# Kernel optimization log

Hardware: AMD Instinct MI355X
Metric: run time of the kernel (lower is better)

## Reference

```python
import math
import jax, jax.numpy as jnp
from jax import lax
import numpy as np

D_MODEL = 1024
BATCH = 4
SEQ = 8192
DEPTH = 2

GRID_W = 64
CTX_LEN = 256
HEAD_DIM = 64
N_HEADS = D_MODEL // HEAD_DIM
HEADS_A = N_HEADS // 2
HEADS_B = N_HEADS - HEADS_A
GQA_GROUP = 4
KV_A = HEADS_A // GQA_GROUP
KV_B = HEADS_B // GQA_GROUP
WINDOW = 128
Q_BLOCK = 128
HEADS_C = D_MODEL // (2 * HEAD_DIM)
FFN_HIDDEN = ((8 * D_MODEL // 3 + 255) // 256) * 256
ROPE_THETA = 10000.0
EPS = 1e-6
NEG_INF = -1e30
N_EVEN = (DEPTH + 1) // 2
N_ODD = DEPTH // 2
EVEN_IN = (HEADS_A + 2 * KV_A + HEADS_B + 2 * KV_B) * HEAD_DIM
EVEN_OUT = (HEADS_A + HEADS_B) * HEAD_DIM
ODD_IN = 3 * 2 * HEADS_C * HEAD_DIM
ODD_OUT = HEADS_C * 2 * HEAD_DIM


def _rms(x, w):
    xf = x.astype(jnp.float32)
    y = xf * lax.rsqrt(jnp.mean(xf * xf, axis=-1, keepdims=True) + EPS)
    return (y * w.astype(jnp.float32)).astype(x.dtype)


def _axial_tables(rows):
    row = jnp.repeat(jnp.arange(rows, dtype=jnp.float32), GRID_W)
    col = jnp.tile(jnp.arange(GRID_W, dtype=jnp.float32), rows)
    n_freq = HEAD_DIM // 4
    inv = ROPE_THETA ** (-jnp.arange(n_freq, dtype=jnp.float32) / n_freq)
    ang = jnp.concatenate([row[:, None] * inv, col[:, None] * inv], axis=-1)
    return jnp.cos(ang), jnp.sin(ang)


def _rope(x, cos, sin):
    n = x.shape[1]
    bshape = (1, n) + (1,) * (x.ndim - 3) + (HEAD_DIM // 2,)
    c = cos.reshape(bshape).astype(x.dtype)
    s = sin.reshape(bshape).astype(x.dtype)
    xp = x.reshape(*x.shape[:-1], HEAD_DIM // 2, 2)
    x0, x1 = xp[..., 0], xp[..., 1]
    return jnp.stack([x0 * c - x1 * s, x0 * s + x1 * c], axis=-1).reshape(x.shape)


def _softmax(s, sink):
    if sink is None:
        return jax.nn.softmax(s, axis=-1)
    m = jnp.maximum(jnp.max(s, axis=-1, keepdims=True), sink)
    p = jnp.exp(s - m)
    return p / (jnp.sum(p, axis=-1, keepdims=True) + jnp.exp(sink - m))


def _to_blocks(q):
    b, n = q.shape[:2]
    return jnp.moveaxis(q.reshape(b, n // Q_BLOCK, Q_BLOCK, *q.shape[2:]), 1, 0)


def _from_blocks(o):
    o = jnp.moveaxis(o, 0, 1)
    return o.reshape(o.shape[0], o.shape[1] * o.shape[2], -1)


def _window_attend(q, k_lat, v_lat, k_ctx, v_ctx, sink):
    n = q.shape[1]
    n_ctx = k_ctx.shape[1]
    span = Q_BLOCK + 2 * WINDOW
    pad = ((0, 0), (WINDOW, WINDOW), (0, 0), (0, 0))
    k_pad = jnp.pad(k_lat, pad)
    v_pad = jnp.pad(v_lat, pad)
    scale = HEAD_DIM ** -0.5
    sink_b = sink.astype(jnp.float32)[None, :, :, None, None]

    def one_block(args):
        qb, i = args
        start = i * Q_BLOCK
        kw = lax.dynamic_slice_in_dim(k_pad, start, span, axis=1)
        vw = lax.dynamic_slice_in_dim(v_pad, start, span, axis=1)
        qpos = start + jnp.arange(Q_BLOCK)
        kpos = start - WINDOW + jnp.arange(span)
        ok = (jnp.abs(qpos[:, None] - kpos[None, :]) <= WINDOW) & (kpos[None, :] >= 0) & (kpos[None, :] < n)
        s_c = jnp.einsum('bqhgd,bkhd->bhgqk', qb, k_ctx).astype(jnp.float32) * scale
        s_w = jnp.einsum('bqhgd,bkhd->bhgqk', qb, kw).astype(jnp.float32) * scale
        s_w = jnp.where(ok, s_w, NEG_INF)
        p = _softmax(jnp.concatenate([s_c, s_w], axis=-1), sink_b).astype(v_lat.dtype)
        return (jnp.einsum('bhgqk,bkhd->bqhgd', p[..., :n_ctx], v_ctx)
                + jnp.einsum('bhgqk,bkhd->bqhgd', p[..., n_ctx:], vw))

    out = lax.map(one_block, (_to_blocks(q), jnp.arange(n // Q_BLOCK)))
    return _from_blocks(out)


def _dense_attend(q, k, v, sink):
    scale = HEAD_DIM ** -0.5
    sink_b = None if sink is None else sink.astype(jnp.float32)[None, :, :, None, None]

    def one_block(qb):
        s = jnp.einsum('bqhgd,bkhd->bhgqk', qb, k).astype(jnp.float32) * scale
        p = _softmax(s, sink_b).astype(v.dtype)
        return jnp.einsum('bhgqk,bkhd->bqhgd', p, v)

    return _from_blocks(lax.map(one_block, _to_blocks(q)))


def _diff_attend(q, k, v, lam):
    scale = HEAD_DIM ** -0.5

    def one_block(qb):
        s = jnp.einsum('bqhad,bkhad->bhaqk', qb, k).astype(jnp.float32) * scale
        p = jax.nn.softmax(s, axis=-1)
        a = (p[:, :, 0] - lam * p[:, :, 1]).astype(v.dtype)
        return jnp.einsum('bhqk,bkhe->bqhe', a, v)

    out = lax.map(one_block, _to_blocks(q))
    out = jnp.moveaxis(out, 0, 1)
    return out.reshape(out.shape[0], out.shape[1] * out.shape[2], *out.shape[3:])


def _even_mixer(hx, hc, w_in, w_out, qn_a, kn_a, qn_b, kn_b, sink_a, cos, sin, with_ctx):
    d = HEAD_DIM
    cuts = [int(v) for v in np.cumsum([HEADS_A * d, KV_A * d, KV_A * d, HEADS_B * d, KV_B * d])]

    def heads(p, use_rope):
        b, n = p.shape[:2]
        qa, ka, va, qb, kb, vb = jnp.split(p, cuts, axis=-1)
        qa = _rms(qa.reshape(b, n, HEADS_A, d), qn_a)
        ka = _rms(ka.reshape(b, n, KV_A, d), kn_a)
        qb = _rms(qb.reshape(b, n, HEADS_B, d), qn_b)
        kb = _rms(kb.reshape(b, n, KV_B, d), kn_b)
        if use_rope:
            qa, ka, qb, kb = _rope(qa, cos, sin), _rope(ka, cos, sin), _rope(qb, cos, sin), _rope(kb, cos, sin)
        return (qa.reshape(b, n, KV_A, GQA_GROUP, d), ka, va.reshape(b, n, KV_A, d),
                qb.reshape(b, n, KV_B, GQA_GROUP, d), kb, vb.reshape(b, n, KV_B, d))

    qa_x, ka_x, va_x, qb_x, kb_x, vb_x = heads(hx @ w_in, True)
    qa_c, ka_c, va_c, qb_c, kb_c, vb_c = heads(hc @ w_in, False)
    sink = sink_a.reshape(KV_A, GQA_GROUP)
    oa_x = _window_attend(qa_x, ka_x, va_x, ka_c, va_c, sink)
    ob_x = _dense_attend(qb_x, jnp.concatenate([kb_c, kb_x], axis=1),
                         jnp.concatenate([vb_c, vb_x], axis=1), None)
    out_x = jnp.concatenate([oa_x, ob_x], axis=-1) @ w_out
    out_c = None
    if with_ctx:
        oa_c = _dense_attend(qa_c, ka_c, va_c, sink)
        ob_c = _dense_attend(qb_c, kb_c, vb_c, None)
        out_c = jnp.concatenate([oa_c, ob_c], axis=-1) @ w_out
    return out_x, out_c


def _odd_mixer(hx, hc, w_in, w_out, qn, kn, lq1, lk1, lq2, lk2, subln_w, lam_init, cos, sin, with_ctx):
    d = HEAD_DIM
    qs = 2 * HEADS_C * d

    def heads(p, use_rope):
        b, n = p.shape[:2]
        q, k, v = jnp.split(p, [qs, 2 * qs], axis=-1)
        q = _rms(q.reshape(b, n, HEADS_C, 2, d), qn)
        k = _rms(k.reshape(b, n, HEADS_C, 2, d), kn)
        if use_rope:
            q, k = _rope(q, cos, sin), _rope(k, cos, sin)
        return q, k, v.reshape(b, n, HEADS_C, 2 * d)

    q_x, k_x, v_x = heads(hx @ w_in, True)
    q_c, k_c, v_c = heads(hc @ w_in, False)
    f32 = jnp.float32
    lam = (jnp.exp(jnp.sum(lq1.astype(f32) * lk1.astype(f32)))
           - jnp.exp(jnp.sum(lq2.astype(f32) * lk2.astype(f32))) + lam_init)

    def finish(o):
        o = _rms(o, subln_w) * (1.0 - lam_init)
        return o.reshape(o.shape[0], o.shape[1], -1) @ w_out

    o_x = _diff_attend(q_x, jnp.concatenate([k_c, k_x], axis=1), jnp.concatenate([v_c, v_x], axis=1), lam)
    out_x = finish(o_x)
    out_c = None
    if with_ctx:
        out_c = finish(_diff_attend(q_c, k_c, v_c, lam))
    return out_x, out_c


def _swiglu(h, w_in, w_out):
    gate, up = jnp.split(h @ w_in, 2, axis=-1)
    return (jax.nn.silu(gate) * up) @ w_out


def setup_inputs(seed: int = 0) -> dict:
    key = jax.random.key(seed)
    ks = jax.random.split(key, 26)
    f32 = jnp.float32

    def nrm(k, shape, s):
        return jax.random.normal(k, shape, f32) * s

    def gain(k, shape):
        return 1.0 + 0.02 * jax.random.normal(k, shape, f32)

    D, F, d = D_MODEL, FFN_HIDDEN, HEAD_DIM
    return {
        "x": nrm(ks[0], (BATCH, SEQ, D), 1.0),
        "c": nrm(ks[1], (BATCH, D), 1.0),
        "ctx": nrm(ks[2], (BATCH, CTX_LEN, D), 1.0),
        "c_ctx": nrm(ks[3], (D,), 1.0),
        "mod_w": nrm(ks[4], (DEPTH, D, 6 * D), 0.5 * D ** -0.5),
        "mod_b": nrm(ks[5], (DEPTH, 6 * D), 0.02),
        "norm_mix_w": gain(ks[6], (DEPTH, D)),
        "norm_ffn_w": gain(ks[7], (DEPTH, D)),
        "ev_w_in": nrm(ks[8], (N_EVEN, D, EVEN_IN), D ** -0.5),
        "ev_w_out": nrm(ks[9], (N_EVEN, EVEN_OUT, D), EVEN_OUT ** -0.5),
        "ev_qn_a": gain(ks[10], (N_EVEN, d)),
        "ev_kn_a": gain(ks[11], (N_EVEN, d)),
        "ev_qn_b": gain(ks[12], (N_EVEN, d)),
        "ev_kn_b": gain(ks[13], (N_EVEN, d)),
        "ev_sink_a": nrm(ks[14], (N_EVEN, HEADS_A), 0.5),
        "od_w_in": nrm(ks[15], (N_ODD, D, ODD_IN), D ** -0.5),
        "od_w_out": nrm(ks[16], (N_ODD, ODD_OUT, D), ODD_OUT ** -0.5),
        "od_qn": gain(ks[17], (N_ODD, d)),
        "od_kn": gain(ks[18], (N_ODD, d)),
        "od_lq1": nrm(ks[19], (N_ODD, d), 0.1),
        "od_lk1": nrm(ks[20], (N_ODD, d), 0.1),
        "od_lq2": nrm(ks[21], (N_ODD, d), 0.1),
        "od_lk2": nrm(ks[22], (N_ODD, d), 0.1),
        "od_subln": gain(ks[23], (N_ODD, 2 * d)),
        "ffn_w_in": nrm(ks[24], (DEPTH, D, 2 * F), D ** -0.5),
        "ffn_w_out": nrm(ks[25], (DEPTH, F, D), F ** -0.5),
    }


def reference(x, c, ctx, c_ctx, mod_w, mod_b, norm_mix_w, norm_ffn_w,
              ev_w_in, ev_w_out, ev_qn_a, ev_kn_a, ev_qn_b, ev_kn_b, ev_sink_a,
              od_w_in, od_w_out, od_qn, od_kn, od_lq1, od_lk1, od_lq2, od_lk2, od_subln,
              ffn_w_in, ffn_w_out):
    n_lat = x.shape[1]
    ROWS = n_lat // GRID_W
    cos, sin = _axial_tables(ROWS)
    s_c = jax.nn.silu(c)
    s_cc = jax.nn.silu(c_ctx)[None, :]
    for l in range(DEPTH):
        last = l == DEPTH - 1
        i = l // 2
        mx = (s_c @ mod_w[l] + mod_b[l])[:, None, :]
        mc = (s_cc @ mod_w[l] + mod_b[l])[:, None, :]
        shx1, scx1, gx1, shx2, scx2, gx2 = jnp.split(mx, 6, axis=-1)
        shc1, scc1, gc1, shc2, scc2, gc2 = jnp.split(mc, 6, axis=-1)
        hx = _rms(x, norm_mix_w[l]) * (1.0 + scx1) + shx1
        hc = _rms(ctx, norm_mix_w[l]) * (1.0 + scc1) + shc1
        if l % 2 == 0:
            ax, ac = _even_mixer(hx, hc, ev_w_in[i], ev_w_out[i], ev_qn_a[i], ev_kn_a[i],
                                 ev_qn_b[i], ev_kn_b[i], ev_sink_a[i], cos, sin, not last)
        else:
            lam_init = 0.8 - 0.6 * math.exp(-0.3 * l)
            ax, ac = _odd_mixer(hx, hc, od_w_in[i], od_w_out[i], od_qn[i], od_kn[i],
                                od_lq1[i], od_lk1[i], od_lq2[i], od_lk2[i], od_subln[i],
                                lam_init, cos, sin, not last)
        x = x + gx1 * ax
        x = x + gx2 * _swiglu(_rms(x, norm_ffn_w[l]) * (1.0 + scx2) + shx2, ffn_w_in[l], ffn_w_out[l])
        if not last:
            ctx = ctx + gc1 * ac
            ctx = ctx + gc2 * _swiglu(_rms(ctx, norm_ffn_w[l]) * (1.0 + scc2) + shc2, ffn_w_in[l], ffn_w_out[l])
    return x
```

## Files before the change

kernel.hip:

```cpp
#include <hip/hip_runtime.h>
#include <hip/hip_cooperative_groups.h>
#include <cstdio>
#include <cstdint>
template <int CTRL> __device__ __forceinline__ float dppf(float v) { return __builtin_bit_cast(float, __builtin_amdgcn_update_dpp(0, __builtin_bit_cast(int, v), CTRL, 0xf, 0xf, true)); }
__device__ __forceinline__ float xsum16(float v) { float a = v, b = v; asm volatile("s_nop 1\n\tv_permlane16_swap_b32 %0, %1" : "+v"(a), "+v"(b)); return a + b; }
__device__ __forceinline__ float xsum32(float v) { float a = v, b = v; asm volatile("s_nop 1\n\tv_permlane32_swap_b32 %0, %1" : "+v"(a), "+v"(b)); return a + b; }
__device__ __forceinline__ float xsum8(float v) { v += dppf<0xB1>(v); v += dppf<0x4E>(v); v += dppf<0x141>(v); return v; }
__device__ __forceinline__ float xsum64(float v) { v = xsum8(v); v += dppf<0x140>(v); v = xsum16(v); return xsum32(v); }
namespace pg8 {
#define PG8_LAS __attribute__((address_space(3)))
typedef unsigned short bf16_t;
typedef short bf16x8 __attribute__((ext_vector_type(8)));
typedef float f32x4 __attribute__((ext_vector_type(4)));
typedef unsigned u32x4 __attribute__((ext_vector_type(4)));
constexpr int BM = 256, BK = 64, HALF = 128, HTB = HALF * BK * 2  , STAGE_BYTES = 8 * HTB, NXCD = 8, WGM = 8;

__host__ __device__ __forceinline__ int lds_byte(int r, int c) { const int st = (r >> 4) * 2 + (c >> 5), rr = r & 15, cc = c & 31, ob = rr * 64 + cc * 2; return st * 1024 + (ob ^ (((ob >> 9) & 1) << 5)); }
__host__ __device__ __forceinline__ void stage_rc(int b, int& R, int& C) { const int st = b / 1024, sb = b % 1024, swz = sb ^ (((sb >> 9) & 1) << 5); R = (st >> 1) * 16 + swz / 64; C = (st & 1) * 32 + (swz % 64) / 2; }
__host__ __device__ __forceinline__ int perm32(int rho) { const int n = rho >> 4, i = rho & 15; return 8 * (i >> 2) + 4 * n + (i & 3); }

struct Unit { int pm, pn; };
struct Gemm { const bf16_t* A; const bf16_t* Bt; int M, N, K; };

struct StaticOrder {
// ... 480 lines not shown
  const unsigned lds0=(unsigned)(uintptr_t)shm;
  float*wsf=(float*)(shm+WS_)+wid*64;
  const bf16*ksrc=Kh+(long)lane*PK+wid*8;
  const bf16*vsrc=Vh+(long)(16*(wid&3)+(lane>>2))*PV+(wid>>2)*32+(lane&3)*8;
  #define TROW(t) (64*(t)+((MODE==1&&(t)>=4)?(q0-128):0))
  const unsigned kdst=lds0+LDS_K+wid*1024, vdst=lds0+LDS_V+wid*1024;
  #define DMA_K(t,slot) glds16(ksrc+(long)TROW(t)*PK,(unsigned)__builtin_amdgcn_readfirstlane(kdst+(slot)))
  #define DMA_V(t,slot) do{ glds16(vsrc+(long)TROW(t)*PV,(unsigned)__builtin_amdgcn_readfirstlane(vdst+2*(slot))); glds16(vsrc+(long)TROW(t)*PV+64,(unsigned)__builtin_amdgcn_readfirstlane(vdst+2*(slot)+8192)); }while(0)
  const int vb0=(int)(lds0+LDS_V)+((lane>>4)&1)*32+(lane&3)*8+(4*hi+((lane&15)>>2))*64;
  const char*Kbase=shm+LDS_K; bf16x8 kf[8];
  const lds_cptr shm3=(lds_cptr)shm; const lds_cptr kp0=shm3+LDS_K+hi*1024+r32*16; const lds_cptr vp0=shm3+LDS_V+((lane>>4)&1)*32+(lane&3)*8+(4*hi+((lane&15)>>2))*64;
  DMA_K(0,0);DMA_V(0,0);DMA_K(1,SLOTB);
  bf16x8 qr[4];
  #pragma unroll
  for(int d0=0;d0<4;++d0)qr[d0]=*reinterpret_cast<const bf16x8*>(&Qw[(long)r32*PQ+d0*16+hi*8]);
  float mhat=0.f,l_reg=0.f;f32x16 o[4];o[0]=f32x16{};o[1]=f32x16{};o[2]=f32x16{};o[3]=f32x16{};const f32x16 negm=f32x16{};
  const int qrel=wid*QBLK+r32;
  #define CMASK(P0,P1,t) do{ if(MODE==1&&(t)>=4)wmask(P0,P1,(t),qrel,hi,q0);}while(0)
  bool resc=false;
  #define START(P0,P1) do{ const float rm=rowmax(P0,P1); resc=false; \
    { const float dl=rm; mhat=fadd_s(mhat,dl); \
      _Pragma("unroll") for(int r=0;r<16;++r){P0[r]=fsub_s(P0[r],dl);P1[r]=fsub_s(P1[r],dl);} } \
    _Pragma("unroll") for(int r=0;r<16;++r)P0[r]=__builtin_amdgcn_exp2f(P0[r]); }while(0)
  #define RESC() do{ if(resc){ asm volatile("s_waitcnt lgkmcnt(0)":::"memory"); \
      _Pragma("unroll") for(int d_=0;d_<4;++d_) _Pragma("unroll") for(int r=0;r<16;++r)o[d_][r]*=wsf[crow(r,hi)]; } }while(0)
  f32x16 pA0,pA1,pB0,pB1;
  int sl_prev=0,sl_cur=0,sl_next=SLOTB;
  #define ROT() do{sl_prev=sl_cur;sl_cur=sl_next;sl_next=(sl_next==(NSLOT-1)*SLOTB)?0:sl_next+SLOTB;}while(0)
  DMA_K(2,2*SLOTB);
  WAIT_BAR(4);
  qkt(pA0,pA1,Kbase,qr,negm,r32,hi);asm volatile("s_nop 15\n\ts_nop 7":"+v"(pA0),"+v"(pA1));
  START(pA0,pA1);
  _Pragma("unroll") for(int r=0;r<16;++r)pA1[r]=__builtin_amdgcn_exp2f(pA1[r]);
  WAIT_BAR(0);
  DMA_K(3,0);DMA_V(1,SLOTB);
  ROT();
  kload8(kf,kp0+sl_cur);
  WAIT_BAR(3);
  s16x4 vlo[8],vhi[8]; u32x4 pw0,pw1,pw2,pw3;
  #define PKW(P,B) cvtpk_s(P[B],P[B+1])
  #define PAF(k) __builtin_bit_cast(bf16x8,pw##k)
  #define VFR(i) (bf16x8){vlo[i][0],vlo[i][1],vlo[i][2],vlo[i][3],vhi[i][0],vhi[i][1],vhi[i][2],vhi[i][3]}
  #define PIN(x) asm volatile("":"+v"(x))
  #define MX3(a,b,c) __builtin_fmaxf(__builtin_fmaxf((a),(b)),(c))
  #define GAPA(MF,A0,A1,A2,A3,W0,W1,PW) do{ MF; sacc+=A0; sacc+=A1; sacc+=A2; sacc+=A3; PIN(sacc); W0; W1; PIN(PW); SBAR(); }while(0)
  #define EX(v) __builtin_amdgcn_exp2f(v)
  #define GAPB(MF,X,B) do{ MF; X[B]=EX(X[B]); X[B+1]=EX(X[B+1]); X[B+2]=EX(X[B+2]); X[B+3]=EX(X[B+3]); PIN(X); SBAR(); }while(0)
  #define VRD(i) do{ vlo[i]=vtr(vp_+(((i)>>2)*4096+((i)&3)*1024)); vhi[i]=vtr(vp_+(((i)>>2)*4096+((i)&3)*1024+512)); }while(0)
  #define VRD2(s) do{ vlo[s]=vtr(vp_+((((s)+8)>>2)*4096+((s)&3)*1024)); vhi[s]=vtr(vp_+((((s)+8)>>2)*4096+((s)&3)*1024+512)); SBAR(); }while(0)
  #define GAPB2(MF,X,B) do{ MF; X[B]=EX(X[B]); X[B+1]=EX(X[B+1]); PIN(X); SBAR(); }while(0)
  #define KRD(G,j) do{ if(G){ kload2(kf,kp0+sl_next,j); SBAR(); } }while(0)
  #define STEP(C0,C1,P0,P1,t,GK,GV,GL) do{ SBAR(); \
    const lds_cptr vp_=vp0+2*sl_prev; \
    VRD(0); SBAR(); float sacc=(P0[0]+P0[1]); \
    GAPA(C0=__builtin_amdgcn_mfma_f32_32x32x16_bf16(kf[0],qr[0],negm,0,0,0), P0[2],P0[3],P0[4],P0[5],     pw0[0]=PKW(P0,0), pw0[1]=PKW(P0,2), pw0); \
    VRD(4); SBAR(); GAPA(C1=__builtin_amdgcn_mfma_f32_32x32x16_bf16(kf[1],qr[0],negm,0,0,0), P0[6],P0[7],P0[8],P0[9],     pw0[2]=PKW(P0,4), pw0[3]=PKW(P0,6), pw0); \
    VRD(1); SBAR(); GAPA(C0=__builtin_amdgcn_mfma_f32_32x32x16_bf16(kf[2],qr[1],C0,0,0,0),   P0[10],P0[11],P0[12],P0[13], pw1[0]=PKW(P0,8), pw1[1]=PKW(P0,10), pw1); \
    VRD(5); SBAR(); GAPA(C1=__builtin_amdgcn_mfma_f32_32x32x16_bf16(kf[3],qr[1],C1,0,0,0),   P0[14],P0[15],P1[0],P1[1],   pw1[2]=PKW(P0,12),pw1[3]=PKW(P0,14), pw1); \
    VRD(2); SBAR(); GAPA(C0=__builtin_amdgcn_mfma_f32_32x32x16_bf16(kf[4],qr[2],C0,0,0,0),   P1[2],P1[3],P1[4],P1[5],     pw2[0]=PKW(P1,0), pw2[1]=PKW(P1,2), pw2); \
    VRD(6); SBAR(); GAPA(C1=__builtin_amdgcn_mfma_f32_32x32x16_bf16(kf[5],qr[2],C1,0,0,0),   P1[6],P1[7],P1[8],P1[9],     pw2[2]=PKW(P1,4), pw2[3]=PKW(P1,6), pw2); \
    VRD(3); SBAR(); GAPA(C0=__builtin_amdgcn_mfma_f32_32x32x16_bf16(kf[6],qr[3],C0,0,0,0),   P1[10],P1[11],P1[12],P1[13], pw3[0]=PKW(P1,8), pw3[1]=PKW(P1,10), pw3); \
    VRD(7); SBAR(); GAPA(C1=__builtin_amdgcn_mfma_f32_32x32x16_bf16(kf[7],qr[3],C1,0,0,0),   P1[14],P1[15],0.f,0.f,       pw3[2]=PKW(P1,12),pw3[3]=PKW(P1,14), pw3); \
    l_reg+=sacc; \
    if(GK){DMA_K((t)+3,sl_cur);} if(GV){DMA_V((t)+1,sl_next);} \
    CMASK(C0,C1,t); \
    { float a=MX3(C0[0],C0[1],C1[0]),b=MX3(C0[2],C0[3],C1[1]); a=MX3(a,C1[2],C1[3]); \
      _Pragma("unroll") for(int r=4;r<16;r+=4){a=MX3(a,C0[r],C0[r+1]);b=MX3(b,C0[r+2],C0[r+3]);a=MX3(a,C1[r],C1[r+1]);b=MX3(b,C1[r+2],C1[r+3]);} \
      float rm=__builtin_fmaxf(a,b); { auto rr=__builtin_amdgcn_permlane32_swap(__float_as_uint(rm),__float_as_uint(rm),false,false); rm=__builtin_fmaxf(__uint_as_float(rr[0]),__uint_as_float(rr[1])); } \
      resc=false; rm-=mhat; \
      if(__builtin_expect(__any(rm>(float)THRL),0)){ const float dl=__builtin_fmaxf(rm,0.f); mhat+=dl; \
        const float f=__builtin_amdgcn_exp2f(-dl); l_reg*=f; if(hi==0)wsf[r32]=f; resc=true; } \
      _Pragma("unroll") for(int r=0;r<16;++r){C0[r]-=mhat;C1[r]-=mhat;} } \
    SBAR(); \
    GAPB2(o[0]=__builtin_amdgcn_mfma_f32_32x32x16_bf16(PAF(0),VFR(0),o[0],0,0,0), C0,0); VRD2(0); \
    GAPB2(o[1]=__builtin_amdgcn_mfma_f32_32x32x16_bf16(PAF(0),VFR(4),o[1],0,0,0), C0,2); VRD2(4); \
    KRD(GL,0); GAPB2(o[0]=__builtin_amdgcn_mfma_f32_32x32x16_bf16(PAF(1),VFR(1),o[0],0,0,0), C0,4); VRD2(1); \
    KRD(GL,1); GAPB2(o[1]=__builtin_amdgcn_mfma_f32_32x32x16_bf16(PAF(1),VFR(5),o[1],0,0,0), C0,6); VRD2(5); \
    KRD(GL,2); GAPB2(o[0]=__builtin_amdgcn_mfma_f32_32x32x16_bf16(PAF(2),VFR(2),o[0],0,0,0), C0,8); VRD2(2); \
    KRD(GL,3); GAPB2(o[1]=__builtin_amdgcn_mfma_f32_32x32x16_bf16(PAF(2),VFR(6),o[1],0,0,0), C0,10); VRD2(6); \
    GAPB2(o[0]=__builtin_amdgcn_mfma_f32_32x32x16_bf16(PAF(3),VFR(3),o[0],0,0,0), C0,12); VRD2(3); \
    GAPB2(o[1]=__builtin_amdgcn_mfma_f32_32x32x16_bf16(PAF(3),VFR(7),o[1],0,0,0), C0,14); VRD2(7); \
    GAPB2(o[2]=__builtin_amdgcn_mfma_f32_32x32x16_bf16(PAF(0),VFR(0),o[2],0,0,0), C1,0); \
    GAPB2(o[3]=__builtin_amdgcn_mfma_f32_32x32x16_bf16(PAF(0),VFR(4),o[3],0,0,0), C1,2); \
    GAPB2(o[2]=__builtin_amdgcn_mfma_f32_32x32x16_bf16(PAF(1),VFR(1),o[2],0,0,0), C1,4); \
    GAPB2(o[3]=__builtin_amdgcn_mfma_f32_32x32x16_bf16(PAF(1),VFR(5),o[3],0,0,0), C1,6); \
    GAPB2(o[2]=__builtin_amdgcn_mfma_f32_32x32x16_bf16(PAF(2),VFR(2),o[2],0,0,0), C1,8); \
    GAPB2(o[3]=__builtin_amdgcn_mfma_f32_32x32x16_bf16(PAF(2),VFR(6),o[3],0,0,0), C1,10); \
    GAPB2(o[2]=__builtin_amdgcn_mfma_f32_32x32x16_bf16(PAF(3),VFR(3),o[2],0,0,0), C1,12); \
    GAPB2(o[3]=__builtin_amdgcn_mfma_f32_32x32x16_bf16(PAF(3),VFR(7),o[3],0,0,0), C1,14); \
    }while(0)
  int t=1;
  for(;t+5<NT;t+=2){
    STEP(pB0,pB1,pA0,pA1,t,true,true,true);     WAIT_BAR(3); RESC(); ROT();
    STEP(pA0,pA1,pB0,pB1,t+1,true,true,true);   WAIT_BAR(3); RESC(); ROT();
  }
  #define ENDW(tt) do{ if((tt)+3<NT){WAIT_BAR(3);} else if((tt)+2<NT){WAIT_BAR(2);} else {WAIT_BAR(0);} }while(0)
  for(;t+1<NT;t+=2){
    STEP(pB0,pB1,pA0,pA1,t,(t+3<NT),(t+1<NT),(t+1<NT));       ENDW(t);   RESC(); ROT();
    STEP(pA0,pA1,pB0,pB1,t+1,(t+4<NT),(t+2<NT),(t+2<NT));     ENDW(t+1); RESC(); ROT();
  }
  STEP(pB0,pB1,pA0,pA1,NT-1,false,false,false); RESC();
  { float sacc=pB0[0]+pB0[1]; _Pragma("unroll") for(int r=2;r<16;++r)sacc+=pB0[r]; _Pragma("unroll") for(int r=0;r<16;++r)sacc+=pB1[r]; l_reg+=sacc;
    pw0=(u32x4){PKW(pB0,0),PKW(pB0,2),PKW(pB0,4),PKW(pB0,6)};pw1=(u32x4){PKW(pB0,8),PKW(pB0,10),PKW(pB0,12),PKW(pB0,14)};pw2=(u32x4){PKW(pB1,0),PKW(pB1,2),PKW(pB1,4),PKW(pB1,6)};pw3=(u32x4){PKW(pB1,8),PKW(pB1,10),PKW(pB1,12),PKW(pB1,14)};
    SBAR(); pvw(o,vb0+2*sl_cur,PAF(0),PAF(1),PAF(2),PAF(3)); }
  #undef PKW
  #undef PAF
  #undef VFR
  #undef PIN
  #undef MX3
  #undef GAPA
  #undef GAPB
  #undef EX
  #undef VRD
  #undef VRD2
  #undef GAPB2
  #undef KRD
  #undef STEP
  #undef ENDW
  {auto rr=__builtin_amdgcn_permlane32_swap(__float_as_uint(l_reg),__float_as_uint(l_reg),false,false);l_reg=__uint_as_float(rr[0])+__uint_as_float(rr[1]);}
  l_reg+=__builtin_amdgcn_exp2f(sinkl2-mhat);
  if(hi==0)wsf[32+r32]=l_reg;asm volatile("s_waitcnt lgkmcnt(0)":::"memory");
  float rli[16];
  #pragma unroll
  for(int r=0;r<16;++r)rli[r]=__builtin_amdgcn_rcpf(wsf[32+crow(r,hi)]);
  bf16*Ow=Ou+(long)(wid*QBLK)*PO;
  { bf16*stg=(bf16*)(shm+OST_)+wid*2048;
    #pragma unroll
    for(int p=0;p<2;++p){
      #pragma unroll
      for(int r=0;r<16;++r){const int orow=crow(r,hi);
        #pragma unroll
        for(int d0=0;d0<2;++d0)stg[orow*64+d0*32+r32]=__float2bfloat16(o[2*p+d0][r]*rli[r]);}
      asm volatile("s_waitcnt lgkmcnt(0)":::"memory");
      #pragma unroll
      for(int i=0;i<4;++i){const int row=i*8+(lane>>3),ch=lane&7; const u32x4 v=*(const u32x4*)(stg+row*64+ch*8); ATTN_STORE16(Ow+(long)row*PO+p*64+ch*8,v);}
      asm volatile("s_waitcnt lgkmcnt(0)":::"memory"); } }
  asm volatile("s_waitcnt lgkmcnt(0)\n\ts_barrier":::"memory");
  #undef DMA_K
  #undef TROW
  #undef DMA_V
  #undef CMASK
  #undef START
  #undef RESC
  #undef ROT
}
#undef SBAR
#undef WAIT_BAR
}
namespace cg = cooperative_groups;
constexpr int NWAVES = 8;
constexpr int DM = 1024, NB = 4, NSEQ = 8192, NCTX = 256, RPB = 8448, MROWS = NB * RPB  , FFH = 2816;
constexpr int QKVP = 3072;
constexpr size_t MiB = 1u << 20;
constexpr size_t WS_MOD = 1 * MiB;
constexpr size_t WS_ROPE = 1 * MiB + 512 * 1024;
constexpr size_t WS_WIN0 = 2 * MiB, WS_WOUT0 = 5 * MiB, WS_WIN1 = 7 * MiB, WS_WOUT1 = 13 * MiB, WS_WF1 = 15 * MiB, WS_WF2 = 37 * MiB;
constexpr size_t WS_CTXS = 48 * MiB;
constexpr size_t WS_HN = 52 * MiB;
constexpr size_t WS_QKV = 118 * MiB;
constexpr size_t WS_O1 = 318 * MiB, WS_O2 = 384 * MiB;
constexpr size_t WS_END = 450 * MiB;
constexpr int LDS_BYTES = 147456;

#define LAS __attribute__((address_space(3)))
typedef unsigned short bf16;
typedef unsigned v4u __attribute__((ext_vector_type(4)));
typedef float f32x4 __attribute__((ext_vector_type(4)));
__device__ __forceinline__ unsigned f2bf(float f) { unsigned u = __builtin_bit_cast(unsigned, f); return (u + 0x7fffu + ((u >> 16) & 1u)) >> 16; }
__device__ __forceinline__ unsigned pk2(float lo, float hi) { return f2bf(lo) | (f2bf(hi) << 16); }
__device__ __forceinline__ float bf2f(unsigned short h) { return __builtin_bit_cast(float, (unsigned)h << 16); }
__device__ __forceinline__ float wave_sum(float v) { return xsum64(v); }
__device__ __forceinline__ float silu_f(float v) { return v / (1.0f + expf(-v)); }

struct Args { const float* in[26]; float* out; unsigned char* ws; };

__device__ __forceinline__ void transpose_item(const float* W, int K, int N, bf16* WT, int k0, int n0, int pr0, LAS float* scr, int lane) {
#pragma unroll 8
    for (int i = 0; i < 32; ++i) { const int kk = 2 * i + (lane >> 5); scr[kk * 33 + (lane & 31)] = W[(size_t)(k0 + kk) * N + n0 + (lane & 31)]; }
    asm volatile("s_waitcnt lgkmcnt(0)" ::: "memory");
    const int c = lane & 7;
#pragma unroll
    for (int j = 0; j < 4; ++j) { const int n = (lane >> 3) + 8 * j; const LAS float* s = scr + (8 * c) * 33 + n;
        v4u o; o.x = pk2(s[0 * 33], s[1 * 33]); o.y = pk2(s[2 * 33], s[3 * 33]); o.z = pk2(s[4 * 33], s[5 * 33]); o.w = pk2(s[6 * 33], s[7 * 33]);
        *(v4u*)(WT + (size_t)(pr0 + n) * K + k0 + 8 * c) = o; }
    asm volatile("s_waitcnt lgkmcnt(0)" ::: "memory");
}
template <int PMODE> __device__ __forceinline__ void transpose_matrix_item(const float* W, int K, int N, bf16* WT, int item, LAS float* scr, int lane) {
    const int nblk = N / 32, kb = item / nblk, nb = item % nblk, k0 = 64 * kb, n0 = 32 * nb;
    int pr0 = n0;
    if (PMODE == 1) { const int pn = n0 >> 8, r = n0 & 255, wc = r >> 6, bj = (r >> 5) & 1; pr0 = pn * 256 + bj * 128 + wc * 32; }
    if (PMODE == 2) { const int half = N / 2, bj = n0 >= half ? 1 : 0, c = n0 - bj * half, pn = c >> 7, q = c & 127; pr0 = pn * 256 + bj * 128 + q; }
    transpose_item(W, K, N, WT, k0, n0, pr0, scr, lane);
}

#ifndef PROBE_REP
#define PROBE_REP 0
#endif
#define PROBE_LOOP(cond) _Pragma("unroll 1") for (int rep_ = 0; rep_ < ((cond) ? 2 : 1); ++rep_)
struct SkipOrder {
    pg8::StaticOrder S; bool skip;
    __device__ void init(int N, bool skip_, int G, int c) { skip = skip_; S.init(skip_ ? NB * NSEQ : MROWS, N, G, c); }
    __device__ __forceinline__ bool next(int i, pg8::Unit& u) const { const bool ok = S.next(i, u); if (skip) u.pm += (u.pm >> 5) + 1; return ok; }
    __device__ __forceinline__ void a_ready(const pg8::Unit&) const {}
    __device__ __forceinline__ void done(const pg8::Unit&) const {}
};
typedef const __attribute__((address_space(4))) Args* KP;
__device__ __forceinline__ KP kargs() { KP p = (KP)__builtin_amdgcn_kernarg_segment_ptr(); asm volatile("" : "+s"(p)); return p; }
#define PH_PTRS \
    KP ka = kargs(); unsigned char* ws = ka->ws; (void)ws; \
    int bx = blockIdx.x; asm volatile("" : "+s"(bx)); const int G = gridDim.x; const int vcu = (G % 8 == 0) ? (bx % 8) * (G / 8) + bx / 8 : bx; const int gw = vcu * NWAVES + wave, NGW = G * NWAVES; (void)gw; (void)NGW; \
    float* MOD = (float*)(ws + WS_MOD); float* COS = (float*)(ws + WS_ROPE); float* SIN = COS + 128 * 16; (void)MOD; (void)COS; (void)SIN; \
    bf16* WIN0 = (bf16*)(ws + WS_WIN0); bf16* WOUT0 = (bf16*)(ws + WS_WOUT0); bf16* WIN1 = (bf16*)(ws + WS_WIN1); bf16* WOUT1 = (bf16*)(ws + WS_WOUT1); (void)WIN0; (void)WOUT0; (void)WIN1; (void)WOUT1; \
    bf16* WF1 = (bf16*)(ws + WS_WF1); bf16* WF2 = (bf16*)(ws + WS_WF2); (void)WF1; (void)WF2; \
    float* CTXS = (float*)(ws + WS_CTXS); bf16* HN = (bf16*)(ws + WS_HN); bf16* QKV = (bf16*)(ws + WS_QKV); bf16* HF = (bf16*)(ws + WS_QKV); (void)CTXS; (void)HN; (void)QKV; (void)HF; \
    bf16* O1 = (bf16*)(ws + WS_O1); bf16* O2 = (bf16*)(ws + WS_O2); (void)O1; (void)O2; \
    const float* x_in = ka->in[0]; const float* ctx_in = ka->in[2]; float* out = ka->out; (void)x_in; (void)ctx_in; (void)out; \
    const float* modl = MOD + (size_t)layer * 5 * 6144; (void)modl;

__global__ void __launch_bounds__(NWAVES * 64, 2) fwd_mega(Args args) {
    extern __shared__ __attribute__((aligned(16))) unsigned char lds[];
    cg::grid_group grid = cg::this_grid();
    LAS unsigned char* ldsl = (LAS unsigned char*)lds;
    const int wave = __builtin_amdgcn_readfirstlane(threadIdx.x >> 6);

    PROBE_LOOP(PROBE_REP == 1)
    {
        const int tid = threadIdx.x, lane = tid & 63; const int layer = 0; PH_PTRS
        LAS float* sS = (LAS float*)ldsl;
        LAS float* red = (LAS float*)(ldsl + 32768);
        for (int i = tid; i < 5 * 1024; i += NWAVES * 64) { const int r = i >> 10, k = i & 1023; const float v = r < 4 ? ka->in[1][r * 1024 + k] : ka->in[3][k]; sS[i] = silu_f(v); }
        __syncthreads();
        for (int task = bx; task < 192; task += G) {
            const int l = task / 96, n0 = (task % 96) * 64;
            const float* W = ka->in[4] + (size_t)l * 1024 * 6144 + n0 + lane;
            float a0 = 0.f, a1 = 0.f, a2 = 0.f, a3 = 0.f, a4 = 0.f;
            const int kb = wave * 128;
#pragma unroll 8
            for (int k = 0; k < 128; ++k) { const float wv = W[(size_t)(kb + k) * 6144];
                a0 += sS[kb + k] * wv; a1 += sS[1024 + kb + k] * wv; a2 += sS[2048 + kb + k] * wv; a3 += sS[3072 + kb + k] * wv; a4 += sS[4096 + kb + k] * wv; }
            red[(wave * 5 + 0) * 64 + lane] = a0; red[(wave * 5 + 1) * 64 + lane] = a1; red[(wave * 5 + 2) * 64 + lane] = a2; red[(wave * 5 + 3) * 64 + lane] = a3; red[(wave * 5 + 4) * 64 + lane] = a4;
            __syncthreads();
            if (tid < 320) { const int r = tid >> 6; float s = ka->in[5][l * 6144 + n0 + lane];
#pragma unroll
                for (int w8 = 0; w8 < 8; ++w8) s += red[(w8 * 5 + r) * 64 + lane];
                MOD[(size_t)(l * 5 + r) * 6144 + n0 + lane] = s; }
            __syncthreads();
        }
        { const int gt = bx * (NWAVES * 64) + tid;
          if (gt < 2048) { const int p = gt >> 4, f = gt & 15;
            const float inv = exp2f(-(float)f * (13.287712379549449f / 16.0f)); const float ang = (float)p * inv;
            const double xa = (double)ang; const double kq = rint(xa * 0.15915494309189535); const double r = xa - kq * 6.283185307179586476925;
            const double r2 = r * r; double sn = 0.0, cs = 0.0, ts = r, tc = 1.0;
            for (int i = 0; i < 16; ++i) { cs += tc; sn += ts; tc = -tc * r2 / (double)((2 * i + 1) * (2 * i + 2)); ts = -ts * r2 / (double)((2 * i + 2) * (2 * i + 3)); }
            COS[gt] = (float)cs; SIN[gt] = (float)sn; } }
        { v4u* pad = (v4u*)(QKV + (size_t)MROWS * QKVP); const int n16 = 128 * QKVP * 2 / 16;
          for (int i = bx * (NWAVES * 64) + tid; i < n16; i += G * NWAVES * 64) pad[i] = (v4u){0u, 0u, 0u, 0u}; }
        LAS float* scr = (LAS float*)(ldsl + wave * 16384);
        constexpr int I_IN0 = 16 * (1536 / 32), I_SQ = 16 * 32, I_IN1 = 16 * (3072 / 32), I_F1 = 16 * (2 * FFH / 32), I_F2 = (FFH / 64) * 32;
        constexpr int NITEMS = I_IN0 + I_SQ + I_IN1 + I_SQ + 2 * I_F1 + 2 * I_F2;
        for (int it = gw; it < NITEMS; it += NGW) {
            int r = it;
            if (r < I_IN0) { transpose_matrix_item<1>(ka->in[8], DM, 1536, WIN0, r, scr, lane); continue; } r -= I_IN0;
            if (r < I_SQ) { transpose_matrix_item<0>(ka->in[9], DM, DM, WOUT0, r, scr, lane); continue; } r -= I_SQ;
            if (r < I_IN1) { transpose_matrix_item<1>(ka->in[15], DM, 3072, WIN1, r, scr, lane); continue; } r -= I_IN1;
            if (r < I_SQ) { transpose_matrix_item<0>(ka->in[16], DM, DM, WOUT1, r, scr, lane); continue; } r -= I_SQ;
            if (r < 2 * I_F1) { const int l = r / I_F1; transpose_matrix_item<2>(ka->in[24] + (size_t)l * DM * 2 * FFH, DM, 2 * FFH, WF1 + (size_t)l * 2 * FFH * DM, r % I_F1, scr, lane); continue; } r -= 2 * I_F1;
            { const int l = r / I_F2; transpose_matrix_item<0>(ka->in[25] + (size_t)l * FFH * DM, FFH, DM, WF2 + (size_t)l * DM * FFH, r % I_F2, scr, lane); }
        }
    }
    grid.sync();

#pragma unroll 1
    for (int layer = 0; layer < 2; ++layer) {
#pragma unroll 1
        for (int which = 0; which < 2; ++which) {
            if (which == 1) {
            }
            PROBE_LOOP(PROBE_REP == 2)
            {
                int lane = threadIdx.x; asm volatile("" : "+v"(lane)); lane &= 63;
                PH_PTRS
                const float* nw = (which ? ka->in[7] : ka->in[6]) + layer * 1024;
                const bool first = (layer == 0 && which == 0);
                for (int R = gw * 4; R < MROWS; R += NGW * 4) {
                    const int b = R / RPB, t = R % RPB;
                    const float* src; const float* mv;
                    if (t < NCTX) { if (layer == 1 && which == 1) continue; src = (first ? ctx_in : CTXS) + ((size_t)b * NCTX + t) * DM; mv = modl + 4 * 6144; }
                    else { src = (first ? x_in : out) + ((size_t)b * NSEQ + (t - NCTX)) * DM; mv = modl + b * 6144; }
                    const float* shp = mv + (which ? 3 : 0) * DM; const float* scp = mv + (which ? 4 : 1) * DM;
                    f32x4 v[4][4]; float ss[4];
#pragma unroll
                    for (int i = 0; i < 4; ++i)
#pragma unroll
                        for (int j = 0; j < 4; ++j) v[i][j] = *(const f32x4*)(src + (size_t)i * DM + 4 * lane + 256 * j);
#pragma unroll
                    for (int i = 0; i < 4; ++i) { float s = 0.f;
#pragma unroll
                        for (int j = 0; j < 4; ++j) s += (v[i][j][0] * v[i][j][0] + v[i][j][1] * v[i][j][1]) + (v[i][j][2] * v[i][j][2] + v[i][j][3] * v[i][j][3]);
                        ss[i] = 1.0f / sqrtf(wave_sum(s) * (1.0f / 1024.0f) + 1e-6f); }
#pragma unroll
                    for (int j = 0; j < 4; ++j) { const f32x4 w4 = *(const f32x4*)(nw + 4 * lane + 256 * j), sh = *(const f32x4*)(shp + 4 * lane + 256 * j), sc = *(const f32x4*)(scp + 4 * lane + 256 * j);
                        const f32x4 ws4 = w4 * (sc + 1.0f);
#pragma unroll
                        for (int i = 0; i < 4; ++i) { const f32x4 y = (v[i][j] * ss[i]) * ws4 + sh;
                            ((unsigned long long*)(HN + (size_t)(R + i) * DM))[lane + 64 * j] = (unsigned long long)pk2(y[0], y[1]) | ((unsigned long long)pk2(y[2], y[3]) << 32); } }
                }
            }
            grid.sync();
            if (which == 0) {
                PROBE_LOOP(PROBE_REP == 3)
                {
                    PH_PTRS
                    const int NW_ = layer == 0 ? 1536 : 3072;
                    pg8::Gemm g{HN, layer == 0 ? WIN0 : WIN1, MROWS, NW_, DM}; pg8::StaticOrder S; S.init(MROWS, NW_, G, bx);
                    pg8::EpiQKV E{QKV, QKVP, layer, layer == 0 ? ka->in[10] : ka->in[17], layer == 0 ? ka->in[11] : ka->in[18], ka->in[12], ka->in[13], COS, SIN, attn_body::C2};
                    pg8::gemm_phase<pg8::EpiQKV, pg8::StaticOrder, true, true>(ldsl, g, S, E);
                }
                grid.sync();
                PROBE_LOOP((PROBE_REP == 4 && layer == 0) || (PROBE_REP == 5 && layer == 1))
                {
                    PH_PTRS
                    typedef attn_body::bf16 abf; const abf* Qb = (const abf*)QKV; const float* sink = ka->in[14];
                    const int NU = layer == 0 ? (1024 + 1024 + 64) : 2048;
                    for (int U = vcu; U < NU; U += G) {
                        const abf *q, *k, *vv; abf* o; int NT = 132, q0 = 0, mode = 0; float sk = -INFINITY;
                        if (layer == 0) {
                            if (U < 2048) { const int isA = U >> 10, i = (U >> 8) & 3, v = U & 255, xcd = v >> 5, j = v & 31, uu = j * 4 + i, gq = uu >> 5, qb = uu & 31, b = xcd >> 1, kvh = xcd & 1, head = kvh * 4 + gq;
                                const size_t qrow = (size_t)b * RPB + NCTX + (size_t)qb * 256, krow = (size_t)b * RPB;
                                if (!isA) { q = Qb + qrow * QKVP + 768 + head * 64; k = Qb + krow * QKVP + 1280 + kvh * 64; vv = Qb + krow * QKVP + 1408 + kvh * 64; o = (abf*)O1 + qrow * DM + 512 + head * 64; }
                                else { q = Qb + qrow * QKVP + head * 64; k = Qb + krow * QKVP + 512 + kvh * 64; vv = Qb + krow * QKVP + 640 + kvh * 64; o = (abf*)O1 + qrow * DM + head * 64; NT = 12; q0 = qb * 256; mode = 1; sk = sink[head] * 1.4426950408889634f; }
                            } else { const int c = U - 2048, b = c >> 4, hh = c & 15; const size_t krow = (size_t)b * RPB; NT = 4;
                                if (hh < 8) { q = Qb + krow * QKVP + hh * 64; k = Qb + krow * QKVP + 512 + (hh >> 2) * 64; vv = Qb + krow * QKVP + 640 + (hh >> 2) * 64; o = (abf*)O1 + krow * DM + hh * 64; sk = sink[hh] * 1.4426950408889634f; }
                                else { const int hb = hh - 8; q = Qb + krow * QKVP + 768 + hb * 64; k = Qb + krow * QKVP + 1280 + (hb >> 2) * 64; vv = Qb + krow * QKVP + 1408 + (hb >> 2) * 64; o = (abf*)O1 + krow * DM + 512 + hb * 64; } }
                        } else {
                            const int i = U >> 8, v = U & 255, xcd = v >> 5, j = v & 31, combo = xcd * 4 + (i >> 1), b = combo >> 3, h = combo & 7, uu = (i & 1) * 32 + j, a = uu >> 5, qb = uu & 31;
                            const size_t qrow = (size_t)b * RPB + NCTX + (size_t)qb * 256, krow = (size_t)b * RPB;
                            q = Qb + qrow * QKVP + (h * 2 + a) * 64; k = Qb + krow * QKVP + 1024 + (h * 2 + a) * 64; vv = Qb + krow * QKVP + 2048 + h * 128; o = (abf*)(a ? O2 : O1) + qrow * DM + h * 128; mode = 2;
                        }
                        sk = __builtin_bit_cast(float, __builtin_amdgcn_readfirstlane(__builtin_bit_cast(int, sk)));
                        if (mode == 2) attn_body::attn_unit_w<8, QKVP, QKVP, QKVP, DM>(q, k, vv, o, NT, (char*)lds);
                        else if (mode == 1) attn_body::attn_unit<1, 8, QKVP, QKVP, QKVP, DM>(q, k, vv, o, NT, q0, sk, (char*)lds);
                        else attn_body::attn_unit<0, 8, QKVP, QKVP, QKVP, DM>(q, k, vv, o, NT, q0, sk, (char*)lds);
                    }
                }
                grid.sync();
                bool ain_hn = false;
                if (layer == 1) {
                    int lane = threadIdx.x; asm volatile("" : "+v"(lane)); lane &= 63;
                    PH_PTRS
                    const float lam_init = 0.8f - 0.6f * 0.7408182206817179f;
                    float d1 = ka->in[19][lane] * ka->in[20][lane], d2 = ka->in[21][lane] * ka->in[22][lane];
                    d1 = wave_sum(d1); d2 = wave_sum(d2);
                    const float lam = expf(d1) - expf(d2) + lam_init;
                    const float* sw = ka->in[23] + (lane & 7) * 16;
                    f32x4 swv[4];
#pragma unroll
                    for (int j = 0; j < 4; ++j) swv[j] = *(const f32x4*)(sw + 4 * j) * (1.0f - lam_init);
                    for (int R0 = gw * 4; R0 < MROWS; R0 += NGW * 4) {
                        if (R0 % RPB < NCTX) continue;
                        v4u a[4][2], c[4][2];
#pragma unroll
                        for (int i = 0; i < 4; ++i) { const v4u* p1 = (const v4u*)(O1 + (size_t)(R0 + i) * DM + lane * 16); const v4u* p2 = (const v4u*)(O2 + (size_t)(R0 + i) * DM + lane * 16);
                            a[i][0] = p1[0]; a[i][1] = p1[1]; c[i][0] = p2[0]; c[i][1] = p2[1]; }
#pragma unroll
                        for (int i = 0; i < 4; ++i) {
                            float o[16]; float ss = 0.f;
#pragma unroll
                            for (int q = 0; q < 2; ++q)
#pragma unroll
                                for (int e = 0; e < 4; ++e) { const unsigned ua = a[i][q][e], uc = c[i][q][e];
                                    const float lo = __builtin_bit_cast(float, ua << 16) - lam * __builtin_bit_cast(float, uc << 16), hi = __builtin_bit_cast(float, ua & 0xffff0000u) - lam * __builtin_bit_cast(float, uc & 0xffff0000u);
                                    o[q * 8 + e * 2] = lo; o[q * 8 + e * 2 + 1] = hi; ss += lo * lo + hi * hi; }
                            ss = xsum8(ss);
                            const float rinv = 1.0f / sqrtf(ss * (1.0f / 128.0f) + 1e-6f);
                            v4u w[2];
#pragma unroll
                            for (int q = 0; q < 2; ++q)
#pragma unroll
                                for (int e = 0; e < 4; ++e) { const int i0 = q * 8 + e * 2; w[q][e] = pk2(o[i0] * rinv * swv[i0 >> 2][i0 & 3], o[i0 + 1] * rinv * swv[(i0 + 1) >> 2][(i0 + 1) & 3]); }
                            v4u* dst = (v4u*)(HN + (size_t)(R0 + i) * DM + lane * 16); dst[0] = w[0]; dst[1] = w[1];
                        }
                    }
                    grid.sync();
                    ain_hn = true;
                }
                PROBE_LOOP(PROBE_REP == 8 && layer == 0)
                {
                    PH_PTRS
                    pg8::Gemm g{ain_hn ? HN : O1, layer == 0 ? WOUT0 : WOUT1, MROWS, DM, DM}; SkipOrder S; S.init(DM, layer == 1, G, bx);
                    pg8::EpiRes E{layer == 0 ? x_in : out, layer == 0 ? ctx_in : CTXS, out, CTXS, modl + 2 * DM};
                    pg8::gemm_phase<pg8::EpiRes, SkipOrder, true, true>(ldsl, g, S, E);
                }
                grid.sync();
            } else {
                PROBE_LOOP(PROBE_REP == 7)
                {
                    PH_PTRS
                    pg8::Gemm g{HN, WF1 + (size_t)layer * 2 * FFH * DM, MROWS, 2 * FFH, DM}; SkipOrder S; S.init(2 * FFH, layer == 1, G, bx);
                    pg8::EpiSwiglu E{HF, FFH};
                    pg8::gemm_phase<pg8::EpiSwiglu, SkipOrder, true, true>(ldsl, g, S, E);
                }
                grid.sync();
                {
                    PH_PTRS
                    pg8::Gemm g{HF, WF2 + (size_t)layer * DM * FFH, MROWS, DM, FFH}; SkipOrder S; S.init(DM, layer == 1, G, bx);
                    pg8::EpiRes E{out, CTXS, out, CTXS, modl + 5 * DM};
                    pg8::gemm_phase<pg8::EpiRes, SkipOrder, true, true>(ldsl, g, S, E);
                }
                if (layer == 0) grid.sync();
            }
        }
    }
}

extern "C" void kernel_launch(void* const* d_in, const int* in_sizes, int n_in, void* d_out, int out_size, void* d_ws, size_t ws_size, hipStream_t stream) {
    static int grid = 0;
    if (grid == 0) {
        if (n_in != 26 || ws_size < WS_END) { fprintf(stderr, "kernel_launch: unexpected n_in %d / ws %zu\n", n_in, ws_size); grid = -1; return; }
        int dev = 0, cus = 0, per_cu = 0;
        hipGetDevice(&dev); hipDeviceGetAttribute(&cus, hipDeviceAttributeMultiprocessorCount, dev);
        hipFuncSetAttribute((const void*)fwd_mega, hipFuncAttributeMaxDynamicSharedMemorySize, LDS_BYTES);
        hipOccupancyMaxActiveBlocksPerMultiprocessor(&per_cu, (const void*)fwd_mega, NWAVES * 64, LDS_BYTES);
        if (per_cu < 1) { fprintf(stderr, "kernel_launch: occupancy query says %d blocks/CU\n", per_cu); per_cu = 1; }
        (void)hipGetLastError();
        grid = cus * 1;
    }
    if (grid < 0) return;
    Args a{};
    for (int i = 0; i < 26; ++i) a.in[i] = (const float*)d_in[i];
    a.out = (float*)d_out; a.ws = (unsigned char*)d_ws;
    void* kargs[] = {&a};
    hipError_t e = hipLaunchCooperativeKernel((const void*)fwd_mega, dim3(grid), dim3(NWAVES * 64), kargs, LDS_BYTES, stream);
    if (e != hipSuccess) fprintf(stderr, "cooperative launch failed: %s (grid %d)\n", hipGetErrorString(e), grid);
}
```

Measured before the change: 4.795 ms.

## Replace cooperative grid.sync with hierarchical per-XCD atomic barrier

```diff
diff --git a/kernel.hip b/kernel.hip
--- a/kernel.hip
+++ b/kernel.hip
@@ -656,6 +656,7 @@
 constexpr int DM = 1024, NB = 4, NSEQ = 8192, NCTX = 256, RPB = 8448, MROWS = NB * RPB  , FFH = 2816;
 constexpr int QKVP = 3072;
 constexpr size_t MiB = 1u << 20;
+constexpr size_t WS_BAR = 0;
 constexpr size_t WS_MOD = 1 * MiB;
 constexpr size_t WS_ROPE = 1 * MiB + 512 * 1024;
 constexpr size_t WS_WIN0 = 2 * MiB, WS_WOUT0 = 5 * MiB, WS_WIN1 = 7 * MiB, WS_WOUT1 = 13 * MiB, WS_WF1 = 15 * MiB, WS_WF2 = 37 * MiB;
@@ -664,7 +665,7 @@
 constexpr size_t WS_QKV = 118 * MiB;
 constexpr size_t WS_O1 = 318 * MiB, WS_O2 = 384 * MiB;
 constexpr size_t WS_END = 450 * MiB;
-constexpr int LDS_BYTES = 147456;
+constexpr int LDS_BYTES = 147456, MISC_OFF = 131072 + 320;
 
 #define LAS __attribute__((address_space(3)))
 typedef unsigned short bf16;
@@ -675,6 +676,74 @@
 __device__ __forceinline__ float bf2f(unsigned short h) { return __builtin_bit_cast(float, (unsigned)h << 16); }
 __device__ __forceinline__ float wave_sum(float v) { return xsum64(v); }
 __device__ __forceinline__ float silu_f(float v) { return v / (1.0f + expf(-v)); }
+
+#define XB_TMO      128
+#define XB_XCNT(j)  (256  + 64 * (j))
+#define XB_XSUB(j)  (1280 + 64 * (j))
+#define XB_XGEN(j)  (2304 + 64 * (j))
+#define XB_TOP      3328
+#define XB_TOPGEN   3392
+#define XCD_BAR_WORDS 3456
+#define XB_SPIN_CAP (1u << 18)
+
+__device__ __forceinline__ unsigned xb_ld(unsigned* p)              { return __hip_atomic_load(p, __ATOMIC_RELAXED, __HIP_MEMORY_SCOPE_AGENT); }
+__device__ __forceinline__ unsigned xb_add(unsigned* p, unsigned v) { return __hip_atomic_fetch_add(p, v, __ATOMIC_RELAXED, __HIP_MEMORY_SCOPE_AGENT); }
+__device__ __forceinline__ unsigned xb_xcc_id() { return (unsigned)__builtin_amdgcn_s_getreg((3 << 11) | 20) & 0xFu; }
+#define XB_SPIN(cond, bar) do { unsigned _sp = 0; while (cond) { __builtin_amdgcn_s_sleep(1); \
+    if ((++_sp & 255u) == 0u) { if (xb_ld(&(bar)[XB_TMO])) break; if (_sp > XB_SPIN_CAP) { atomicAdd(&(bar)[XB_TMO], 1u); break; } } } } while (0)
+
+struct XcdBarrier {
+    unsigned* bar; unsigned x;
+    volatile LAS unsigned* st;
+};
+
+__device__ __forceinline__ XcdBarrier xcd_barrier_post(unsigned* bar, volatile LAS unsigned* st) {
+    XcdBarrier b; b.bar = bar; b.x = xb_xcc_id(); b.st = st;
+    if (threadIdx.x == 0) (void)xb_add(&bar[XB_XCNT(b.x)], 1u);
+    return b;
+}
+__device__ __forceinline__ void xcd_barrier_complete(unsigned* bar, unsigned x, unsigned& nloc, unsigned& nx) {
+    const unsigned G = gridDim.x * gridDim.y * gridDim.z;
+    unsigned sum, cnt, mine, sp = 0u;
+    for (;;) {
+        sum = 0u; cnt = 0u; mine = 0u;
+#pragma unroll
+        for (unsigned j = 0; j < 16; ++j) { const unsigned c = xb_ld(&bar[XB_XCNT(j)]); sum += c; cnt += (c > 0u) ? 1u : 0u; mine = (j == x) ? c : mine; }
+        if (sum == G) break;
+        __builtin_amdgcn_s_sleep(1);
+        if ((++sp & 255u) == 0u) { if (xb_ld(&bar[XB_TMO])) break; if (sp > XB_SPIN_CAP) { atomicAdd(&bar[XB_TMO], 1u); break; } }
+    }
+    nloc = mine > 0u ? mine : 1u; nx = cnt > 0u ? cnt : 1u;
+}
+
+__device__ __forceinline__ void xcd_barrier(const XcdBarrier& b) {
+    asm volatile("s_waitcnt vmcnt(0)" ::: "memory");
+    __syncthreads();
+    if (threadIdx.x == 0) {
+        unsigned* bar = b.bar;
+        __builtin_amdgcn_s_waitcnt(0);
+        unsigned nloc = b.st[0], nx = b.st[1];
+        if (nloc == 0u) { xcd_barrier_complete(bar, b.x, nloc, nx); b.st[0] = nloc; b.st[1] = nx; }
+        const unsigned old = xb_add(&bar[XB_XSUB(b.x)], 1u);
+        const unsigned gen = old / nloc;
+        if (old + 1u == (gen + 1u) * nloc) {
+            __builtin_amdgcn_fence(__ATOMIC_RELEASE, "agent");
+            asm volatile("s_waitcnt vmcnt(0)" ::: "memory");
+            const unsigned og = xb_add(&bar[XB_TOP], 1u);
+            const unsigned tg = og / nx;
+            if (og + 1u == (tg + 1u) * nx) xb_add(&bar[XB_TOPGEN], 1u);
+            else XB_SPIN(xb_ld(&bar[XB_TOPGEN]) == tg, bar);
+            __builtin_amdgcn_fence(__ATOMIC_ACQUIRE, "agent");
+            xb_add(&bar[XB_XGEN(b.x)], 1u);
+            asm volatile("s_waitcnt vmcnt(0)" ::: "memory");
+        } else {
+            XB_SPIN(xb_ld(&bar[XB_XGEN(b.x)]) == gen, bar);
+            __builtin_amdgcn_fence(__ATOMIC_ACQUIRE, "agent");
+            asm volatile("s_waitcnt vmcnt(0)" ::: "memory");
+        }
+    }
+    __syncthreads();
+}
 
 struct Args { const float* in[26]; float* out; unsigned char* ws; };
 
@@ -726,6 +795,8 @@
     cg::grid_group grid = cg::this_grid();
     LAS unsigned char* ldsl = (LAS unsigned char*)lds;
     const int wave = __builtin_amdgcn_readfirstlane(threadIdx.x >> 6);
+    if (threadIdx.x < 32) ((LAS unsigned*)(ldsl + MISC_OFF))[threadIdx.x] = 0u;
+    __syncthreads();
 
     PROBE_LOOP(PROBE_REP == 1)
     {
@@ -757,6 +828,7 @@
             const double r2 = r * r; double sn = 0.0, cs = 0.0, ts = r, tc = 1.0;
             for (int i = 0; i < 16; ++i) { cs += tc; sn += ts; tc = -tc * r2 / (double)((2 * i + 1) * (2 * i + 2)); ts = -ts * r2 / (double)((2 * i + 2) * (2 * i + 3)); }
             COS[gt] = (float)cs; SIN[gt] = (float)sn; } }
+        if (bx == 0) { unsigned* bw = (unsigned*)(ws + WS_BAR); for (int i = tid; i < XCD_BAR_WORDS; i += NWAVES * 64) bw[i] = 0u; }
         { v4u* pad = (v4u*)(QKV + (size_t)MROWS * QKVP); const int n16 = 128 * QKVP * 2 / 16;
           for (int i = bx * (NWAVES * 64) + tid; i < n16; i += G * NWAVES * 64) pad[i] = (v4u){0u, 0u, 0u, 0u}; }
         LAS float* scr = (LAS float*)(ldsl + wave * 16384);
@@ -773,6 +845,12 @@
         }
     }
     grid.sync();
+    { KP ka = kargs(); (void)xcd_barrier_post((unsigned*)(ka->ws + WS_BAR), (volatile LAS unsigned*)(ldsl + MISC_OFF) + 8); }
+#define XBAR() do { KP ka_ = kargs(); XcdBarrier b_; b_.bar = (unsigned*)(ka_->ws + WS_BAR); b_.x = xb_xcc_id(); b_.st = (volatile LAS unsigned*)(ldsl + MISC_OFF) + 8; xcd_barrier(b_); } while (0)
+#if PROBE_REP == 9
+#pragma unroll 1
+    for (int q_ = 0; q_ < 32; ++q_) XBAR();
+#endif
 
 #pragma unroll 1
     for (int layer = 0; layer < 2; ++layer) {
@@ -810,7 +888,7 @@
                             ((unsigned long long*)(HN + (size_t)(R + i) * DM))[lane + 64 * j] = (unsigned long long)pk2(y[0], y[1]) | ((unsigned long long)pk2(y[2], y[3]) << 32); } }
                 }
             }
-            grid.sync();
+            XBAR();
             if (which == 0) {
                 PROBE_LOOP(PROBE_REP == 3)
                 {
@@ -820,7 +898,7 @@
                     pg8::EpiQKV E{QKV, QKVP, layer, layer == 0 ? ka->in[10] : ka->in[17], layer == 0 ? ka->in[11] : ka->in[18], ka->in[12], ka->in[13], COS, SIN, attn_body::C2};
                     pg8::gemm_phase<pg8::EpiQKV, pg8::StaticOrder, true, true>(ldsl, g, S, E);
                 }
-                grid.sync();
+                XBAR();
                 PROBE_LOOP((PROBE_REP == 4 && layer == 0) || (PROBE_REP == 5 && layer == 1))
                 {
                     PH_PTRS
@@ -847,7 +925,7 @@
                         else attn_body::attn_unit<0, 8, QKVP, QKVP, QKVP, DM>(q, k, vv, o, NT, q0, sk, (char*)lds);
                     }
                 }
-                grid.sync();
+                XBAR();
                 bool ain_hn = false;
                 if (layer == 1) {
                     int lane = threadIdx.x; asm volatile("" : "+v"(lane)); lane &= 63;
@@ -885,7 +963,7 @@
                             v4u* dst = (v4u*)(HN + (size_t)(R0 + i) * DM + lane * 16); dst[0] = w[0]; dst[1] = w[1];
                         }
                     }
-                    grid.sync();
+                    XBAR();
                     ain_hn = true;
                 }
                 PROBE_LOOP(PROBE_REP == 8 && layer == 0)
@@ -895,7 +973,7 @@
                     pg8::EpiRes E{layer == 0 ? x_in : out, layer == 0 ? ctx_in : CTXS, out, CTXS, modl + 2 * DM};
                     pg8::gemm_phase<pg8::EpiRes, SkipOrder, true, true>(ldsl, g, S, E);
                 }
-                grid.sync();
+                XBAR();
             } else {
                 PROBE_LOOP(PROBE_REP == 7)
                 {
@@ -904,14 +982,14 @@
                     pg8::EpiSwiglu E{HF, FFH};
                     pg8::gemm_phase<pg8::EpiSwiglu, SkipOrder, true, true>(ldsl, g, S, E);
                 }
-                grid.sync();
+                XBAR();
                 {
                     PH_PTRS
                     pg8::Gemm g{HF, WF2 + (size_t)layer * DM * FFH, MROWS, DM, FFH}; SkipOrder S; S.init(DM, layer == 1, G, bx);
                     pg8::EpiRes E{out, CTXS, out, CTXS, modl + 5 * DM};
                     pg8::gemm_phase<pg8::EpiRes, SkipOrder, true, true>(ldsl, g, S, E);
                 }
-                if (layer == 0) grid.sync();
+                if (layer == 0) XBAR();
             }
         }
     }
```

New measurement: 4.531 ms. 5.5% less time.
